# Kernel optimization log

Hardware: AMD Instinct MI355X
Metric: run time of the kernel (lower is better)

The kernel has to match this reference:

```python
"""Hybrid YOCO-style decoder trunk: gated linear attention (GLA) self-decoder layers followed by
forgetting-attention (FoX) cross-decoder layers that all read one shared K/V (plus shared forget-gate
cumulative sums) computed from the residual stream after the last GLA layer.
Each layer: macaron half-step SwiGLU -> token mixer -> half-step SwiGLU + gated per-layer input embedding,
every sub-layer wrapped in DeepNorm post-LayerNorm: x <- LN(alpha * x + sublayer(x)).

Inputs:  x (BATCH, SEQ, D_MODEL) float32, p (DEPTH, BATCH, SEQ, PLE_DIM) float32, plus weights.
Output:  (BATCH, SEQ, D_MODEL).
"""
import jax, jax.numpy as jnp
from jax import lax

D_MODEL = 1024
BATCH = 2
SEQ = 16384
DEPTH = 4

N_A = DEPTH // 2
N_B = DEPTH - N_A

GLA_HEADS = 4
GLA_KD = D_MODEL // 2
GLA_VD = D_MODEL
GLA_DK = GLA_KD // GLA_HEADS
GLA_DV = GLA_VD // GLA_HEADS
GLA_RANK = 16
GLA_TAU = 16.0
GLA_CHUNK = 64

FOX_HEADS = 16
FOX_HEAD_DIM = 64
FOX_WIDTH = FOX_HEADS * FOX_HEAD_DIM
FOX_BLOCK = 128

D_FF = 2816
PLE_DIM = 256
LN_EPS = 1e-5
DEEPNORM_ALPHA = (2 * DEPTH) ** 0.25
DEEPNORM_BETA = (8 * DEPTH) ** -0.25


def layer_norm(x, g, b):
    xf = x.astype(jnp.float32)
    mu = jnp.mean(xf, axis=-1, keepdims=True)
    var = jnp.mean(jnp.square(xf - mu), axis=-1, keepdims=True)
    return ((xf - mu) * lax.rsqrt(var + LN_EPS) * g + b).astype(x.dtype)


def swiglu(x, w_in, w_out):
    g, u = jnp.split(x @ w_in, 2, axis=-1)
    return (jax.nn.silu(g) * u) @ w_out


def _to_chunks(t, hd):
    b, s, _ = t.shape
    return t.reshape(b, s // GLA_CHUNK, GLA_CHUNK, GLA_HEADS, hd).transpose(0, 3, 1, 2, 4)


def gla_mixer(x, w_in, w_a2, b_a, gn_g, gn_b, w_o):
    """Chunked gated linear attention: S_t = diag(a_t) S_{t-1} + k_t^T v_t, o_t = q_t S_t."""
    bsz, s, _ = x.shape
    proj = x @ w_in
    q, k, v, r, a_lr = jnp.split(
        proj, [GLA_KD, 2 * GLA_KD, 2 * GLA_KD + GLA_VD, 2 * GLA_KD + 2 * GLA_VD], axis=-1)
    log_a = jax.nn.log_sigmoid((a_lr @ w_a2).astype(jnp.float32) + b_a) / GLA_TAU

    q = _to_chunks(q * (GLA_DK ** -0.5), GLA_DK)
    k = _to_chunks(k, GLA_DK)
    v = _to_chunks(v, GLA_DV)
    bcum = jnp.cumsum(_to_chunks(log_a, GLA_DK), axis=3)
    b_last = bcum[..., -1:, :]

    q_dec = q * jnp.exp(bcum)
    k_intra = k * jnp.exp(-bcum)
    k_state = k * jnp.exp(b_last - bcum)

    causal = jnp.tril(jnp.ones((GLA_CHUNK, GLA_CHUNK), dtype=bool))
    attn = jnp.einsum('bhncd,bhnsd->bhncs', q_dec, k_intra)
    attn = jnp.where(causal, attn, 0.0)
    o_intra = jnp.einsum('bhncs,bhnsv->bhncv', attn, v.astype(attn.dtype))

    def step(state, inp):
        q_c, k_c, v_c, dec_c = inp
        o_c = jnp.einsum('bhcd,bhdv->bhcv', q_c, state)
        state = state * dec_c[..., None] + jnp.einsum('bhcd,bhcv->bhdv', k_c, v_c.astype(state.dtype))
        return state, o_c

    state0 = jnp.zeros((bsz, GLA_HEADS, GLA_DK, GLA_DV), dtype=q_dec.dtype)
    xs = (jnp.moveaxis(q_dec, 2, 0), jnp.moveaxis(k_state, 2, 0),
          jnp.moveaxis(v, 2, 0), jnp.moveaxis(jnp.exp(b_last[..., 0, :]), 2, 0))
    _, o_inter = lax.scan(step, state0, xs)
    o = o_intra + jnp.moveaxis(o_inter, 0, 2)

    o = o.transpose(0, 2, 3, 1, 4).reshape(bsz, s, GLA_HEADS, GLA_DV)
    o = layer_norm(o, gn_g.reshape(GLA_HEADS, GLA_DV), gn_b.reshape(GLA_HEADS, GLA_DV))
    o = o.reshape(bsz, s, GLA_VD).astype(x.dtype) * jax.nn.silu(r)
    return o @ w_o


def fox_shared_kv(h, w_kvf, b_f):
    """Shared K, V and cumulative log forget gates for all FoX layers, from stream h."""
    bsz, s, _ = h.shape
    kvf = h @ w_kvf
    k, v, f_logit = jnp.split(kvf, [FOX_WIDTH, 2 * FOX_WIDTH], axis=-1)
    log_f = jax.nn.log_sigmoid(f_logit.astype(jnp.float32) + b_f)
    c = jnp.cumsum(log_f, axis=1).transpose(0, 2, 1)
    k = k.reshape(bsz, s, FOX_HEADS, FOX_HEAD_DIM).transpose(0, 2, 1, 3)
    v = v.reshape(bsz, s, FOX_HEADS, FOX_HEAD_DIM).transpose(0, 2, 1, 3)
    return k, v, c


def fox_mixer(x, k, v, c, w_in, w_o):
    """Forgetting attention: logit[t,s] = q_t.k_s/sqrt(d) + c_t - c_s (s <= t), softmax, output gate."""
    bsz, s, _ = x.shape
    q, g = jnp.split(x @ w_in, 2, axis=-1)
    q = (q * (FOX_HEAD_DIM ** -0.5)).reshape(bsz, s, FOX_HEADS, FOX_HEAD_DIM).transpose(0, 2, 1, 3)
    nb = s // FOX_BLOCK
    q_blocks = q.reshape(bsz, FOX_HEADS, nb, FOX_BLOCK, FOX_HEAD_DIM).transpose(2, 0, 1, 3, 4)
    c_blocks = c.reshape(bsz, FOX_HEADS, nb, FOX_BLOCK).transpose(2, 0, 1, 3)
    k_pos = jnp.arange(s)

    def one_block(args):
        qb, cb, start = args
        logits = jnp.einsum('bhqd,bhkd->bhqk', qb, k).astype(jnp.float32)
        logits = logits + cb[..., :, None] - c[:, :, None, :]
        q_pos = start + jnp.arange(FOX_BLOCK)
        logits = jnp.where(k_pos[None, :] <= q_pos[:, None], logits, -jnp.inf)
        probs = jax.nn.softmax(logits, axis=-1)
        return jnp.einsum('bhqk,bhkd->bhqd', probs.astype(v.dtype), v)

    o = lax.map(one_block, (q_blocks, c_blocks, jnp.arange(nb) * FOX_BLOCK))
    o = o.transpose(1, 0, 3, 2, 4).reshape(bsz, s, FOX_WIDTH)
    o = o * jax.nn.sigmoid(g)
    return o @ w_o


def setup_inputs(seed: int = 0) -> dict:
    key = jax.random.key(seed)
    ks = jax.random.split(key, 32)
    f32 = jnp.float32

    def nrm(k, shape, fan_in, scale=1.0):
        return jax.random.normal(k, shape, f32) * (scale * fan_in ** -0.5)

    def gain(k, shape):
        return 1.0 + 0.02 * jax.random.normal(k, shape, f32)

    def bias(k, shape):
        return 0.02 * jax.random.normal(k, shape, f32)

    gla_in_width = 2 * GLA_KD + 2 * GLA_VD + GLA_RANK
    return {
        "x": jax.random.normal(ks[0], (BATCH, SEQ, D_MODEL), f32),
        "p": jax.random.normal(ks[1], (DEPTH, BATCH, SEQ, PLE_DIM), f32),
        "ffn1_w_in": nrm(ks[2], (DEPTH, D_MODEL, 2 * D_FF), D_MODEL),
        "ffn1_w_out": nrm(ks[3], (DEPTH, D_FF, D_MODEL), D_FF, DEEPNORM_BETA),
        "ln1_g": gain(ks[4], (DEPTH, D_MODEL)),
        "ln1_b": bias(ks[5], (DEPTH, D_MODEL)),
        "gla_w_in": nrm(ks[6], (N_A, D_MODEL, gla_in_width), D_MODEL),
        "gla_w_a2": nrm(ks[7], (N_A, GLA_RANK, GLA_KD), GLA_RANK),
        "gla_b_a": bias(ks[8], (N_A, GLA_KD)),
        "gla_gn_g": gain(ks[9], (N_A, GLA_VD)),
        "gla_gn_b": bias(ks[10], (N_A, GLA_VD)),
        "gla_w_o": nrm(ks[11], (N_A, GLA_VD, D_MODEL), GLA_VD, DEEPNORM_BETA),
        "fox_w_kvf": nrm(ks[12], (D_MODEL, 2 * FOX_WIDTH + FOX_HEADS), D_MODEL),
        "fox_b_f": 2.0 + 2.0 * jax.random.uniform(ks[13], (FOX_HEADS,), f32),
        "fox_w_in": nrm(ks[14], (N_B, D_MODEL, 2 * FOX_WIDTH), D_MODEL),
        "fox_w_o": nrm(ks[15], (N_B, FOX_WIDTH, D_MODEL), FOX_WIDTH, DEEPNORM_BETA),
        "ln2_g": gain(ks[16], (DEPTH, D_MODEL)),
        "ln2_b": bias(ks[17], (DEPTH, D_MODEL)),
        "ffn2_w_in": nrm(ks[18], (DEPTH, D_MODEL, 2 * D_FF), D_MODEL),
        "ffn2_w_out": nrm(ks[19], (DEPTH, D_FF, D_MODEL), D_FF, DEEPNORM_BETA),
        "ple_w_gate": nrm(ks[20], (DEPTH, D_MODEL, D_MODEL), D_MODEL),
        "ple_w_proj": nrm(ks[21], (DEPTH, PLE_DIM, D_MODEL), PLE_DIM, DEEPNORM_BETA),
        "ln3_g": gain(ks[22], (DEPTH, D_MODEL)),
        "ln3_b": bias(ks[23], (DEPTH, D_MODEL)),
    }


def reference(x, p, ffn1_w_in, ffn1_w_out, ln1_g, ln1_b, gla_w_in, gla_w_a2, gla_b_a, gla_gn_g,
              gla_gn_b, gla_w_o, fox_w_kvf, fox_b_f, fox_w_in, fox_w_o, ln2_g, ln2_b,
              ffn2_w_in, ffn2_w_out, ple_w_gate, ple_w_proj, ln3_g, ln3_b):
    k_sh = v_sh = c_sh = None
    for i in range(DEPTH):
        if i == N_A:
            k_sh, v_sh, c_sh = fox_shared_kv(x, fox_w_kvf, fox_b_f)
        x = layer_norm(DEEPNORM_ALPHA * x + 0.5 * swiglu(x, ffn1_w_in[i], ffn1_w_out[i]),
                       ln1_g[i], ln1_b[i])
        if i < N_A:
            mix = gla_mixer(x, gla_w_in[i], gla_w_a2[i], gla_b_a[i], gla_gn_g[i], gla_gn_b[i], gla_w_o[i])
        else:
            j = i - N_A
            mix = fox_mixer(x, k_sh, v_sh, c_sh, fox_w_in[j], fox_w_o[j])
        x = layer_norm(DEEPNORM_ALPHA * x + mix, ln2_g[i], ln2_b[i])
        ple = jax.nn.sigmoid(x @ ple_w_gate[i]) * (p[i] @ ple_w_proj[i])
        x = layer_norm(DEEPNORM_ALPHA * x + 0.5 * swiglu(x, ffn2_w_in[i], ffn2_w_out[i]) + ple,
                       ln3_g[i], ln3_b[i])
    return x
```

## Files before the change

kernel.hip:

```cpp
#include <hip/hip_runtime.h>
#include <hip/hip_cooperative_groups.h>
#include <cstdio>
#include <cstdint>
namespace cg = cooperative_groups;
namespace pg8 {
#define PG8_LAS __attribute__((address_space(3)))
typedef unsigned short bf16_t;
typedef short bf16x8 __attribute__((ext_vector_type(8)));
typedef float f32x4 __attribute__((ext_vector_type(4)));
typedef unsigned u32x4 __attribute__((ext_vector_type(4)));
constexpr int BM = 256, BK = 64, HALF = 128, HTB = HALF * BK * 2  , STAGE_BYTES = 8 * HTB, NXCD = 8, WGM = 8;

__host__ __device__ __forceinline__ int lds_byte(int r, int c) { const int st = (r >> 4) * 2 + (c >> 5), rr = r & 15, cc = c & 31, ob = rr * 64 + cc * 2; return st * 1024 + (ob ^ (((ob >> 9) & 1) << 5)); }
__host__ __device__ __forceinline__ void stage_rc(int b, int& R, int& C) { const int st = b / 1024, sb = b % 1024, swz = sb ^ (((sb >> 9) & 1) << 5); R = (st >> 1) * 16 + swz / 64; C = (st & 1) * 32 + (swz % 64) / 2; }
__host__ __device__ __forceinline__ int perm32(int rho) { const int n = rho >> 4, i = rho & 15; return 8 * (i >> 2) + 4 * n + (i & 3); }

struct Unit { int pm, pn; };
struct Gemm { const bf16_t* A; const bf16_t* Bt; int M, N, K; };

struct StaticOrder {
    int nM, nN, nwg, G, c;
    __host__ __device__ void init(int M, int N, int G_, int c_) { nM = M / BM; nN = N / BM; nwg = nM * nN; G = G_; c = c_; }
    __host__ __device__ bool next(int i, Unit& u) const {
        const long L = (long)i * G + c; if (L >= nwg) return false;
        int wgid = (int)L; { const int q = nwg / NXCD, r = nwg % NXCD, xcd = wgid % NXCD, off = wgid / NXCD; wgid = (xcd < r ? xcd * (q + 1) : r * (q + 1) + (xcd - r) * q) + off; }
        const int nig = WGM * nN, gid = wgid / nig, fm = gid * WGM, gsz = (nM - fm) < WGM ? (nM - fm) : WGM;
        u.pm = fm + ((wgid % nig) % gsz); u.pn = (wgid % nig) / gsz; return true;
    }
    __device__ __forceinline__ void a_ready(const Unit&) const {}
    __device__ __forceinline__ void done(const Unit&) const {}
};

__device__ __forceinline__ unsigned cvt_pk_bf16(float lo, float hi) { unsigned r; asm volatile("v_cvt_pk_bf16_f32 %0, %1, %2" : "=v"(r) : "v"(lo), "v"(hi)); return r; }
__device__ __forceinline__ float fsigmoid(float x) { return __builtin_amdgcn_rcpf(1.f + __builtin_amdgcn_exp2f(-1.4426950408889634f * x)); }
__device__ __forceinline__ float bf_lo(unsigned w) { return __uint_as_float(w << 16); }
__device__ __forceinline__ float bf_hi(unsigned w) { return __uint_as_float(w & 0xffff0000u); }
__device__ __forceinline__ float flogsig(float z) { return fminf(z, 0.f) - __logf(1.f + __expf(-fabsf(z))); }
typedef unsigned u32x2 __attribute__((ext_vector_type(2)));
#define EPI_IDS() { int t_ = threadIdx.x; asm volatile("" : "+v"(t_)); const int l_ = t_ & 63, w_ = __builtin_amdgcn_readfirstlane(t_ >> 6); wr = w_ >> 2; wc = w_ & 3; fr = l_ & 15; fq = l_ >> 4; }


struct EpiSwiGLU {
    static constexpr bool PERM = true, AFTER_DRAIN = false;
    bf16_t* H; int ldh;
    __device__ __forceinline__ void operator()(const f32x4 (&acc)[2][2][4][2], const Unit& u, int wr, int wc, int fr, int fq) const {
        EPI_IDS();
        const int row0 = u.pm * BM + wr * 64 + fr, col0 = u.pn * HALF + wc * 32 + 8 * fq;
#pragma unroll
        for (int ai = 0; ai < 2; ++ai)
#pragma unroll
            for (int m = 0; m < 4; ++m) {
                bf16_t* p = H + (size_t)(row0 + ai * HALF + m * 16) * ldh + col0;
                const f32x4 g0 = acc[ai][0][m][0], g1 = acc[ai][0][m][1], u0 = acc[ai][1][m][0], u1 = acc[ai][1][m][1];
                float h[8];
#pragma unroll
                for (int j = 0; j < 4; ++j) { h[j] = g0[j] * fsigmoid(g0[j]) * u0[j]; h[4 + j] = g1[j] * fsigmoid(g1[j]) * u1[j]; }
                u32x4 w; w.x = cvt_pk_bf16(h[0], h[1]); w.y = cvt_pk_bf16(h[2], h[3]); w.z = cvt_pk_bf16(h[4], h[5]); w.w = cvt_pk_bf16(h[6], h[7]);
                *(u32x4*)p = w;
            }
    }
};
struct EpiRes {
    static constexpr bool PERM = false, AFTER_DRAIN = false;
    const float* base; float* out; const bf16_t* add; float alpha, s;
    __device__ __forceinline__ void operator()(const f32x4 (&acc)[2][2][4][2], const Unit& u, int wr, int wc, int fr, int fq) const {
        EPI_IDS();
        const int row0 = u.pm * BM + wr * 64 + fr, col0 = u.pn * BM + wc * 32 + 4 * fq;
#pragma unroll
        for (int ai = 0; ai < 2; ++ai)
#pragma unroll
            for (int m = 0; m < 4; ++m) {
                const size_t off = (size_t)(row0 + ai * HALF + m * 16) * 1024 + col0;
#pragma unroll
                for (int bj = 0; bj < 2; ++bj)
#pragma unroll
                    for (int n = 0; n < 2; ++n) {
                        const size_t o = off + bj * HALF + n * 16;
                        const f32x4 b = *(const f32x4*)(base + o);
                        f32x4 v = b * alpha + acc[ai][bj][m][n] * s;
                        if (add) { const u32x2 a = *(const u32x2*)(add + o); v[0] += bf_lo(a.x); v[1] += bf_hi(a.x); v[2] += bf_lo(a.y); v[3] += bf_hi(a.y); }
                        *(f32x4*)(out + o) = v;
                    }
            }
    }
};
struct EpiSplit {
    static constexpr bool PERM = true, AFTER_DRAIN = false;
    unsigned char* ar; int mode; const float* tbias;
    __device__ __forceinline__ void operator()(const f32x4 (&acc)[2][2][4][2], const Unit& u, int wr, int wc, int fr, int fq) const {
        EPI_IDS();
        const int pn = u.pn; const int row0 = u.pm * BM + wr * 64 + fr;
        const int tail_tile = (mode == 0) ? 12 : (mode == 2 ? 8 : -1);
        if (pn == tail_tile) {
            float* tail = (float*)(ar + ((mode == 0) ? (size_t)192 << 20 : (size_t)474 << 20));
            if (wc == 0 && fq < 2) {
#pragma unroll
                for (int ai = 0; ai < 2; ++ai)
#pragma unroll
                    for (int m = 0; m < 4; ++m)
#pragma unroll
                        for (int n = 0; n < 2; ++n) {
                            f32x4 v = acc[ai][0][m][n]; const int c = 8 * fq + 4 * n;
                            if (mode == 2) {
#pragma unroll
                                for (int j = 0; j < 4; ++j) v[j] = flogsig(v[j] + tbias[c + j]);
                            }
                            *(f32x4*)(tail + (size_t)(row0 + ai * HALF + m * 16) * 16 + c) = v;
                        }
            }
            return;
        }
        size_t boff; int ld, tb; float sc = 1.f;
        if (mode == 0) { if (pn < 2) { boff = 0; ld = 512; tb = 0; sc = 0.08838834764831845f; } else if (pn < 4) { boff = (size_t)32 << 20; ld = 512; tb = 2; } else if (pn < 8) { boff = (size_t)64 << 20; ld = 1024; tb = 4; } else { boff = (size_t)128 << 20; ld = 1024; tb = 8; } }
        else if (mode == 1) { boff = (size_t)280 << 20; ld = 1024; tb = 0; }
        else if (mode == 2) { if (pn < 4) { boff = (size_t)344 << 20; tb = 0; } else { boff = (size_t)408 << 20; tb = 4; } ld = 1024; }
        else { if (pn < 4) { boff = 0; tb = 0; sc = 0.125f * 1.4426950408889634f; } else { boff = (size_t)64 << 20; tb = 4; } ld = 1024; }
        bf16_t* base = (bf16_t*)(ar + boff);
        const int col0 = (pn - tb) * BM + wc * 32 + 8 * fq;
#pragma unroll
        for (int ai = 0; ai < 2; ++ai)
#pragma unroll
            for (int m = 0; m < 4; ++m) {
                bf16_t* rowp = base + (size_t)(row0 + ai * HALF + m * 16) * ld + col0;
#pragma unroll
                for (int bj = 0; bj < 2; ++bj) {
                    const f32x4 v0 = acc[ai][bj][m][0] * sc, v1 = acc[ai][bj][m][1] * sc;
                    u32x4 w; w.x = cvt_pk_bf16(v0[0], v0[1]); w.y = cvt_pk_bf16(v0[2], v0[3]); w.z = cvt_pk_bf16(v1[0], v1[1]); w.w = cvt_pk_bf16(v1[2], v1[3]);
                    *(u32x4*)(rowp + bj * HALF) = w;
                }
            }
    }
};
// ... 361 lines not shown
  }
  STEP(pB0,pB1,pA0,pA1,NT-1,false,false,false); RESC();
  { float sacc=pB0[0]+pB0[1]; _Pragma("unroll") for(int r=2;r<16;++r)sacc+=pB0[r]; _Pragma("unroll") for(int r=0;r<16;++r)sacc+=pB1[r]; l_reg+=sacc;
    pw0=(u32x4){PKW(pB0,0),PKW(pB0,2),PKW(pB0,4),PKW(pB0,6)};pw1=(u32x4){PKW(pB0,8),PKW(pB0,10),PKW(pB0,12),PKW(pB0,14)};pw2=(u32x4){PKW(pB1,0),PKW(pB1,2),PKW(pB1,4),PKW(pB1,6)};pw3=(u32x4){PKW(pB1,8),PKW(pB1,10),PKW(pB1,12),PKW(pB1,14)};
    SBAR(); pv(o,vb0+sl_cur,PAF(0),PAF(1),PAF(2),PAF(3)); }
  #undef PKW
  #undef PAF
  #undef VFR
  #undef PIN
  #undef MX3
  #undef GAPA
  #undef GAPB
  #undef EX
  #undef VRD
  #undef KRD
  #undef STEP
  #undef ENDW
  {auto rr=__builtin_amdgcn_permlane32_swap(__float_as_uint(l_reg),__float_as_uint(l_reg),false,false);l_reg=__uint_as_float(rr[0])+__uint_as_float(rr[1]);}
  if(hi==0)wsf[32+r32]=l_reg;asm volatile("s_waitcnt lgkmcnt(0)":::"memory");
  float rli[16];
  #pragma unroll
  for(int r=0;r<16;++r)rli[r]=__builtin_amdgcn_rcpf(wsf[32+crow(r,hi)]);
  bf16*Ow=O+(rowbase+q0+wid*QBLK)*DM+h*D;
  { bf16*stg=(bf16*)(shm+LDS_OST)+wid*2048;
    #pragma unroll
    for(int r=0;r<16;++r){const int orow=crow(r,hi);
      #pragma unroll
      for(int d0=0;d0<2;++d0)stg[orow*64+d0*32+r32]=__float2bfloat16(o[d0][r]*rli[r]);}
    asm volatile("s_waitcnt lgkmcnt(0)":::"memory");
    const bf16*Gw=Gt+(rowbase+q0+wid*QBLK)*DM+h*D;
    #pragma unroll
    for(int i=0;i<4;++i){const int row=i*8+(lane>>3),ch=lane&7; u32x4 v=*(const u32x4*)(stg+row*64+ch*8); const u32x4 gq=*(const u32x4*)(Gw+(long)row*DM+ch*8);
      #pragma unroll
      for(int e=0;e<4;++e){ const float o0=__uint_as_float(v[e]<<16),o1=__uint_as_float(v[e]&0xffff0000u),g0=__uint_as_float(gq[e]<<16),g1=__uint_as_float(gq[e]&0xffff0000u);
        const float s0=__builtin_amdgcn_rcpf(1.f+__builtin_amdgcn_exp2f(-1.4426950408889634f*g0)),s1=__builtin_amdgcn_rcpf(1.f+__builtin_amdgcn_exp2f(-1.4426950408889634f*g1));
        v[e]=cvtpk_s(o0*s0,o1*s1); }
      ATTN_STORE16(Ow+(long)row*DM+ch*8,v);} }
  asm volatile("s_waitcnt lgkmcnt(0)\n\ts_barrier":::"memory");
  #undef DMA_K
  #undef DMA_V
  #undef LDB
  #undef CMASK
  #undef START
  #undef RESC
  #undef ROT
}
constexpr int ATTN_LDS_BYTES=LDS_BYTES;
struct AttnTensors { const bf16* Q; const bf16* K; const bf16* V; bf16* O; const bf16* G; const float* C; float kmax; };
struct AttnUnit { int bh; int qb; };
struct StaticOrder {
  int vcu,G;
  __device__ __forceinline__ explicit StaticOrder(int grid,int block):vcu((grid%8==0)?(block%8)*(grid/8)+block/8:block),G(grid){}
  __device__ __forceinline__ bool next(int i,AttnUnit&u)const{
    if(G==256){ if(i>=8)return false; const int s=vcu&7; u.bh=vcu>>3; const int qi=i*8+((i&1)?7-s:s); u.qb=NQB-1-qi; return true; }
    const int L=i*G+vcu; if(L>=BATCH*NHEAD*NQB)return false; u.bh=L%(BATCH*NHEAD); u.qb=NQB-1-L/(BATCH*NHEAD); return true; }
  __device__ __forceinline__ void a_ready(const AttnUnit&)const{}
  __device__ __forceinline__ void done(const AttnUnit&)const{}
};
template<class Sched,int THRL=8> __device__ __forceinline__ void attn_phase(char*lds,const AttnTensors&T,const Sched&S){
  AttnUnit u;
  for(int i=0;S.next(i,u);++i){ S.a_ready(u); attn_unit<THRL>(u.bh/NHEAD,u.bh%NHEAD,u.qb,T.Q,T.K,T.V,T.O,T.G,T.C+(long)u.bh*SEQ,T.kmax,lds); S.done(u); }
}
#undef SBAR
#undef WAIT_BAR
}
#ifndef PG8_SP2
#define PG8_SP2 true
#endif
#ifndef PG8_ALIGN
#define PG8_ALIGN true
#endif
constexpr int NWAVES = 8;
constexpr int SEQL = 16384, NB = 2, M = NB * SEQL, D = 1024, FF = 2816, PLE = 256, DEPTH = 4;
constexpr int GLA_IN = 3088, GLA_INP = 3328, KVF_N = 2064, KVF_NP = 2304;
constexpr int NCH = SEQL / 64;
constexpr float LN_EPS = 1e-5f;
constexpr float DN_ALPHA = 1.681792830507429f;
constexpr size_t MiB = 1u << 20;
constexpr size_t WS_W = 1 * MiB, WS_XB = 50 * MiB, WS_AR = 114 * MiB, WS_END = (114 + 476) * MiB;
constexpr size_t OW_F1IN = 0, OW_F1OUT = 5767168, OW_F2IN = 8650752, OW_F2OUT = 14417920, OW_PG = 17301504, OW_PP = 18350080, OW_MIXIN = 18612224, OW_MIXO = 22020096, OW_KVF = 23068672;
constexpr size_t AR_H = 0, AR_PB = 176 * MiB, AR_PLE = 280 * MiB, AR_KSH = 344 * MiB, AR_VSH = 408 * MiB, AR_CSH = 472 * MiB, AR_FLOG = 474 * MiB;
constexpr size_t AR_GQ = 0, AR_GK = 32 * MiB, AR_GV = 64 * MiB, AR_GR = 128 * MiB, AR_GA = 192 * MiB, AR_GD = 194 * MiB, AR_GKT = 196 * MiB, AR_GVT = 228 * MiB, AR_GST = 292 * MiB;
constexpr size_t AR_FQ = 0, AR_FG = 64 * MiB;
constexpr int LDS_BYTES = 150016;
static_assert(attn_body::ATTN_LDS_BYTES <= LDS_BYTES && pg8::STAGE_BYTES <= LDS_BYTES, "LDS map");

#define LAS __attribute__((address_space(3)))
typedef unsigned short bf16;
typedef unsigned v4u __attribute__((ext_vector_type(4)));
typedef unsigned v2u __attribute__((ext_vector_type(2)));
typedef float f32x4 __attribute__((ext_vector_type(4)));
typedef float f32x16 __attribute__((ext_vector_type(16)));
typedef short bf16x8 __attribute__((ext_vector_type(8)));
typedef short bf16x4 __attribute__((ext_vector_type(4)));
#define LDS_WAIT() asm volatile("s_waitcnt lgkmcnt(0)" ::: "memory")
__device__ __forceinline__ unsigned pk2(float lo, float hi) { typedef float f2 __attribute__((ext_vector_type(2))); typedef __bf16 b2 __attribute__((ext_vector_type(2))); f2 v = {lo, hi}; b2 b = __builtin_convertvector(v, b2); return __builtin_bit_cast(unsigned, b); }
__device__ __forceinline__ float bflo(unsigned w) { return __uint_as_float(w << 16); }
__device__ __forceinline__ float bfhi(unsigned w) { return __uint_as_float(w & 0xffff0000u); }
template <int O> __device__ __forceinline__ float swz_xor(float v) { return __int_as_float(__builtin_amdgcn_ds_swizzle(__float_as_int(v), (O << 10) | 0x1f)); }
__device__ __forceinline__ float half_sum(float v) { auto rr = __builtin_amdgcn_permlane32_swap(__float_as_uint(v), __float_as_uint(v), false, false); return __uint_as_float(rr[0]) + __uint_as_float(rr[1]); }
__device__ __forceinline__ float half_max(float v) { auto rr = __builtin_amdgcn_permlane32_swap(__float_as_uint(v), __float_as_uint(v), false, false); return fmaxf(__uint_as_float(rr[0]), __uint_as_float(rr[1])); }
__device__ __forceinline__ float wave_sum(float v) { v += swz_xor<1>(v); v += swz_xor<2>(v); v += swz_xor<4>(v); v += swz_xor<8>(v); v += swz_xor<16>(v); return half_sum(v); }
__device__ __forceinline__ float wave_max(float v) { v = fmaxf(v, swz_xor<1>(v)); v = fmaxf(v, swz_xor<2>(v)); v = fmaxf(v, swz_xor<4>(v)); v = fmaxf(v, swz_xor<8>(v)); v = fmaxf(v, swz_xor<16>(v)); return half_max(v); }

#define XB_TMO      128
#define XB_XCNT(j)  (256  + 64 * (j))
#define XB_XSUB(j)  (1280 + 64 * (j))
#define XB_XGEN(j)  (2304 + 64 * (j))
#define XB_TOP      3328
#define XB_TOPGEN   3392
#define XCD_BAR_WORDS 3456
#define XB_SPIN_CAP (1u << 18)

__device__ __forceinline__ unsigned xb_ld(unsigned* p)              { return __hip_atomic_load(p, __ATOMIC_RELAXED, __HIP_MEMORY_SCOPE_AGENT); }
__device__ __forceinline__ unsigned xb_add(unsigned* p, unsigned v) { return __hip_atomic_fetch_add(p, v, __ATOMIC_RELAXED, __HIP_MEMORY_SCOPE_AGENT); }
__device__ __forceinline__ unsigned xb_xcc_id() { return (unsigned)__builtin_amdgcn_s_getreg((3 << 11) | 20) & 0xFu; }
#define XB_SPIN(cond, bar) do { unsigned _sp = 0; while (cond) { __builtin_amdgcn_s_sleep(1); \
    if ((++_sp & 255u) == 0u) { if (xb_ld(&(bar)[XB_TMO])) break; if (_sp > XB_SPIN_CAP) { atomicAdd(&(bar)[XB_TMO], 1u); break; } } } } while (0)

struct XcdBarrier {
    unsigned* bar; unsigned x;
    volatile LAS unsigned* st;
};

__device__ __forceinline__ XcdBarrier xcd_barrier_post(unsigned* bar, volatile LAS unsigned* st) {
    XcdBarrier b; b.bar = bar; b.x = xb_xcc_id(); b.st = st;
    if (threadIdx.x == 0) (void)xb_add(&bar[XB_XCNT(b.x)], 1u);
    return b;
}
__device__ __forceinline__ void xcd_barrier_complete(unsigned* bar, unsigned x, unsigned& nloc, unsigned& nx) {
    const unsigned G = gridDim.x * gridDim.y * gridDim.z;
    unsigned sum, cnt, mine, sp = 0u;
    for (;;) {
        sum = 0u; cnt = 0u; mine = 0u;
#pragma unroll
        for (unsigned j = 0; j < 16; ++j) { const unsigned c = xb_ld(&bar[XB_XCNT(j)]); sum += c; cnt += (c > 0u) ? 1u : 0u; mine = (j == x) ? c : mine; }
// ... 32 lines not shown
    }
    __syncthreads();
}

struct Args { const float* in[24]; float* out; unsigned char* ws; };

struct Frame {
    unsigned char* lds; unsigned char* ws; unsigned char* ar;
    int tid, lane, wave, G, gw, NGW, bx;
};

__device__ __forceinline__ void tr_item(const float* __restrict__ W, int K, int N, int nblk, bf16* __restrict__ WT, int mode, float* scr, int item, int lane) {
    const int kb = item / nblk, nb = item % nblk, k0 = 64 * kb, n0 = 32 * nb;
    const int nn = n0 + (lane & 31); const bool ok = nn < N;
#pragma unroll 8
    for (int i = 0; i < 32; ++i) { const int kk = 2 * i + (lane >> 5); scr[kk * 33 + (lane & 31)] = ok ? W[(size_t)(k0 + kk) * N + nn] : 0.f; }
    LDS_WAIT();
    const int c = lane & 7;
#pragma unroll
    for (int j = 0; j < 4; ++j) { const int n = (lane >> 3) + 8 * j; const float* s = scr + (8 * c) * 33 + n;
        v4u o; o.x = pk2(s[0 * 33], s[1 * 33]); o.y = pk2(s[2 * 33], s[3 * 33]); o.z = pk2(s[4 * 33], s[5 * 33]); o.w = pk2(s[6 * 33], s[7 * 33]);
        const int gn = n0 + n; int drow = gn;
        if (mode) drow = (gn < FF) ? (gn / 128) * 256 + (gn % 128) : ((gn - FF) / 128) * 256 + 128 + ((gn - FF) % 128);
        *(v4u*)(WT + (size_t)drow * K + k0 + 8 * c) = o; }
    LDS_WAIT();
}
__device__ __forceinline__ void convert_weights(const Frame& F, const float* w_f1in, const float* w_f2in, const float* w_f1out, const float* w_f2out, const float* w_pg, const float* w_pp, const float* w_glain, const float* w_foxin, const float* w_glao, const float* w_foxo, const float* w_kvf, int L, bool with_kvf) {
    float* scr = (float*)(F.lds + F.wave * 16384);
    bf16* Wb = (bf16*)(F.ws + WS_W);
    const int I0 = 16 * 176, I1 = 44 * 32, I4 = 16 * 32, I5 = 4 * 32, I6 = (L < 2) ? 16 * (GLA_INP / 32) : 16 * 64, I7 = 16 * 32, I8 = with_kvf ? 16 * (KVF_NP / 32) : 0;
    const int NIT = 2 * I0 + 2 * I1 + I4 + I5 + I6 + I7 + I8;
    for (int it = F.gw; it < NIT; it += F.NGW) {
        int r = it;
        if (r < I0) { tr_item(w_f1in + (size_t)L * D * 2 * FF, D, 2 * FF, 176, Wb + OW_F1IN, 1, scr, r, F.lane); continue; } r -= I0;
        if (r < I0) { tr_item(w_f2in + (size_t)L * D * 2 * FF, D, 2 * FF, 176, Wb + OW_F2IN, 1, scr, r, F.lane); continue; } r -= I0;
        if (r < I1) { tr_item(w_f1out + (size_t)L * FF * D, FF, D, 32, Wb + OW_F1OUT, 0, scr, r, F.lane); continue; } r -= I1;
        if (r < I1) { tr_item(w_f2out + (size_t)L * FF * D, FF, D, 32, Wb + OW_F2OUT, 0, scr, r, F.lane); continue; } r -= I1;
        if (r < I4) { tr_item(w_pg + (size_t)L * D * D, D, D, 32, Wb + OW_PG, 0, scr, r, F.lane); continue; } r -= I4;
        if (r < I5) { tr_item(w_pp + (size_t)L * PLE * D, PLE, D, 32, Wb + OW_PP, 0, scr, r, F.lane); continue; } r -= I5;
        if (r < I6) { if (L < 2) tr_item(w_glain + (size_t)L * D * GLA_IN, D, GLA_IN, GLA_INP / 32, Wb + OW_MIXIN, 0, scr, r, F.lane);
                      else tr_item(w_foxin + (size_t)(L - 2) * D * 2048, D, 2048, 64, Wb + OW_MIXIN, 0, scr, r, F.lane); continue; } r -= I6;
        if (r < I7) { tr_item((L < 2) ? w_glao + (size_t)L * D * D : w_foxo + (size_t)(L - 2) * D * D, D, D, 32, Wb + OW_MIXO, 0, scr, r, F.lane); continue; } r -= I7;
        tr_item(w_kvf, D, KVF_N, KVF_NP / 32, Wb + OW_KVF, 0, scr, r, F.lane);
    }
}
__device__ __forceinline__ void cvt_rows(const Frame& F, const float* __restrict__ src, bf16* __restrict__ dst, size_t n) {
    const size_t nthr = (size_t)F.G * 512, t0 = (size_t)F.bx * 512 + F.tid;
    for (size_t i = t0 * 8; i < n; i += nthr * 8) {
        const f32x4 a = *(const f32x4*)(src + i), b = *(const f32x4*)(src + i + 4);
        v4u o; o.x = pk2(a[0], a[1]); o.y = pk2(a[2], a[3]); o.z = pk2(b[0], b[1]); o.w = pk2(b[2], b[3]);
        *(v4u*)(dst + i) = o;
    }
}
__device__ __forceinline__ void ln_phase(const Frame& F, const float* __restrict__ g, const float* __restrict__ bta, float* X, bf16* XB) {
    f32x4 gv[4], bv[4];
#pragma unroll
    for (int j = 0; j < 4; ++j) { gv[j] = ((const f32x4*)g)[F.lane + 64 * j]; bv[j] = ((const f32x4*)bta)[F.lane + 64 * j]; }
    for (int m = F.gw; m < M; m += F.NGW) {
        f32x4* xr = (f32x4*)(X + (size_t)m * D) + F.lane;
        f32x4 v[4]; float s = 0.f;
#pragma unroll
        for (int j = 0; j < 4; ++j) { v[j] = xr[64 * j]; s += (v[j][0] + v[j][1]) + (v[j][2] + v[j][3]); }
        const float mean = wave_sum(s) * (1.f / D); float s2 = 0.f;
#pragma unroll
        for (int j = 0; j < 4; ++j) { v[j] = v[j] - mean; s2 += (v[j][0] * v[j][0] + v[j][1] * v[j][1]) + (v[j][2] * v[j][2] + v[j][3] * v[j][3]); }
        const float rstd = 1.f / sqrtf(wave_sum(s2) * (1.f / D) + LN_EPS);
        v2u* o8 = (v2u*)(XB + (size_t)m * D) + F.lane;
#pragma unroll
        for (int j = 0; j < 4; ++j) { const f32x4 y = v[j] * rstd * gv[j] + bv[j]; xr[64 * j] = y; v2u w; w.x = pk2(y[0], y[1]); w.y = pk2(y[2], y[3]); o8[64 * j] = w; }
    }
}
__device__ __forceinline__ void cumsum_phase(const Frame& F, const float* __restrict__ flog, float* __restrict__ cs) {
    float* sh = (float*)F.lds;
    for (int u = F.bx; u < NB * 16; u += F.G) {
        const int b = u >> 4, h = u & 15; const float* src = flog + ((size_t)b * SEQL + (size_t)F.tid * 32) * 16 + h;
        float tot = 0.f;
#pragma unroll 8
        for (int i = 0; i < 32; ++i) tot += src[i * 16];
        __syncthreads();
        sh[F.tid] = tot;
        __syncthreads();
        float pre = 0.f;
        for (int i = 0; i < F.tid; ++i) pre += sh[i];
        float* dst = cs + (size_t)u * SEQL + F.tid * 32;
#pragma unroll 8
        for (int i = 0; i < 32; ++i) { pre += src[i * 16]; dst[i] = pre; }
    }
}
__device__ __forceinline__ void kmax_phase(const Frame& F, const bf16* __restrict__ KS, unsigned* cell) {
    float mx = 0.f;
    for (int m = F.gw; m < M; m += F.NGW) {
        const v4u a = *(const v4u*)(KS + (size_t)m * D + F.lane * 16), b = *(const v4u*)(KS + (size_t)m * D + F.lane * 16 + 8);
        float ss = 0.f;
#pragma unroll
        for (int e = 0; e < 4; ++e) { const float x0 = bflo(a[e]), x1 = bfhi(a[e]), y0 = bflo(b[e]), y1 = bfhi(b[e]); ss += x0 * x0 + x1 * x1 + y0 * y0 + y1 * y1; }
        ss += swz_xor<1>(ss); ss += swz_xor<2>(ss);
        mx = fmaxf(mx, ss);
    }
    mx = wave_max(mx);
    if (F.lane == 0) atomicMax(cell, __float_as_uint(mx));
}
__device__ __forceinline__ unsigned f2bf1(float x) { return pk2(x, 0.f) & 0xffffu; }
#define MFMA32(a, b, c) __builtin_amdgcn_mfma_f32_32x32x16_bf16((a), (b), (c), 0, 0, 0)
#define MFMA16(a, b, c) __builtin_amdgcn_mfma_f32_16x16x32_bf16((a), (b), (c), 0, 0, 0)
__device__ __forceinline__ void gla_prep(const Frame& F, const float* __restrict__ wa2, const float* __restrict__ ba) {
    bf16* GQ = (bf16*)(F.ar + AR_GQ); bf16* GK = (bf16*)(F.ar + AR_GK); const bf16* GV = (const bf16*)(F.ar + AR_GV); const float* GA = (const float*)(F.ar + AR_GA);
    float* GD = (float*)(F.ar + AR_GD); bf16* GKT = (bf16*)(F.ar + AR_GKT); bf16* GVT = (bf16*)(F.ar + AR_GVT);
    float* sa = (float*)F.lds; bf16* sv = (bf16*)(F.lds + 4096);
    const int j = F.tid;
    float w[16];
#pragma unroll
    for (int m = 0; m < 16; ++m) w[m] = wa2[m * 512 + j];
    const float bj = ba[j];
    for (int cu = F.bx; cu < NB * NCH; cu += F.G) {
        const size_t m0 = (size_t)cu * 64;
        __syncthreads();
        if (F.tid < 256) ((f32x4*)sa)[F.tid] = ((const f32x4*)(GA + m0 * 16))[F.tid];
        __syncthreads();
        float cum = 0.f; unsigned kt[32];
#pragma unroll
        for (int r = 0; r < 64; ++r) {
            const f32x4 a0 = ((const f32x4*)sa)[r * 4], a1 = ((const f32x4*)sa)[r * 4 + 1], a2 = ((const f32x4*)sa)[r * 4 + 2], a3 = ((const f32x4*)sa)[r * 4 + 3];
// ... 155 lines not shown
        }
    }
    if (blockIdx.x == 0) for (int i = threadIdx.x; i < XCD_BAR_WORDS; i += NWAVES * 64) ((unsigned*)(a.ws + 4096))[i] = 0u;
#define TAB(i) (tab[(i)])
    convert_weights(F, a.in[2], a.in[18], a.in[3], a.in[19], a.in[20], a.in[21], a.in[6], a.in[14], a.in[11], a.in[15], a.in[12], 0, true);
    cvt_rows(F, a.in[0], (bf16*)(a.ws + WS_XB), (size_t)M * D);
    grid.sync();

    volatile int* const ctl = (volatile int*)(lds_raw + LDS_BYTES - 16);
    volatile LAS unsigned* const bst = (volatile LAS unsigned*)((LAS unsigned char*)lds_raw + LDS_BYTES - 32);
    if (threadIdx.x == 0) { ctl[0] = 0; bst[0] = 0u; bst[1] = 0u; }
    __syncthreads();
    (void)xcd_barrier_post((unsigned*)(a.ws + 4096), bst);
    for (;;) {
        {
            const int step = __builtin_amdgcn_readfirstlane(ctl[0]);
            if (step >= 49) break;
            const int L = (step < 13) ? 0 : (step < 26 ? 1 : (step < 38 ? 2 : 3));
            const int st = step - ((L == 0) ? 0 : (L == 1 ? 13 : (L == 2 ? 26 : 38)));
            const unsigned long long prog = (L < 2) ? 0xCBA9876543210ull : (L == 2 ? 0xCBA987FE210Dull : 0xCBA987FE210ull);
            const int code = (int)((prog >> (4 * st)) & 15ull);
#define STEP_FRAME() \
            const unsigned char* ka = (const unsigned char*)__builtin_amdgcn_kernarg_segment_ptr(); \
            unsigned char* ws = *(unsigned char* const volatile*)(ka + 25 * 8); float* X = *(float* const volatile*)(ka + 24 * 8); \
            F.lds = lds_raw; F.ws = ws; F.ar = ws + WS_AR; \
            { int t_ = threadIdx.x, b_ = blockIdx.x, g_ = gridDim.x; asm volatile("" : "+v"(t_), "+s"(b_), "+s"(g_)); F.tid = t_; F.bx = b_; F.G = g_; } \
            F.lane = F.tid & 63; F.wave = __builtin_amdgcn_readfirstlane(F.tid >> 6); \
            F.gw = F.bx * NWAVES + F.wave; F.NGW = F.G * NWAVES; \
            LAS unsigned char* lds3 = (LAS unsigned char*)lds_raw; \
            const float** const tab = (const float**)(ws + 64); \
            bf16* const Wb = (bf16*)(ws + WS_W); bf16* const XB = (bf16*)(ws + WS_XB); bf16* const HB = (bf16*)(F.ar + AR_H); bf16* const PB = (bf16*)(F.ar + AR_PB); bf16* const PLEB = (bf16*)(F.ar + AR_PLE); \
            bf16* const KSH = (bf16*)(F.ar + AR_KSH); bf16* const VSH = (bf16*)(F.ar + AR_VSH); float* const CSH = (float*)(F.ar + AR_CSH); float* const FLOG = (float*)(F.ar + AR_FLOG); \
            (void)lds3; (void)tab; (void)Wb; (void)XB; (void)HB; (void)PB; (void)PLEB; (void)KSH; (void)VSH; (void)CSH; (void)FLOG; (void)X;
            switch (code) {
#ifndef NO_SWIGLU
            case 0: case 10: { STEP_FRAME()
#ifndef NO_PLE
                if (code == 10) {
                    pg8::Gemm g{XB, Wb + OW_PG, M, D, D}; pg8::StaticOrder S; S.init(M, D, F.G, F.bx);
                    pg8::EpiPle E{PLEB};
                    pg8::gemm_phase<pg8::EpiPle, pg8::StaticOrder, PG8_ALIGN, PG8_SP2>(lds3, g, S, E);
                }
#endif
                pg8::Gemm g{XB, Wb + (code == 0 ? OW_F1IN : OW_F2IN), M, 2 * FF, D}; pg8::StaticOrder S; S.init(M, 2 * FF, F.G, F.bx);
                pg8::EpiSwiGLU E{HB, FF};
#ifdef PROBE_DOUBLE_SWIGLU
                for (int rep_ = 0; rep_ < 2; ++rep_)
#endif
                pg8::gemm_phase<pg8::EpiSwiGLU, pg8::StaticOrder, PG8_ALIGN, PG8_SP2>(lds3, g, S, E);
            } break;
#endif
#ifndef NO_RES
            case 1: case 7: case 11: { STEP_FRAME()
                const bf16* A = (code == 7) ? ((L < 2) ? (const bf16*)(F.ar + AR_GV) : (const bf16*)(F.ar + AR_FQ)) : HB;
                const bf16* Wt = Wb + (code == 1 ? OW_F1OUT : (code == 7 ? OW_MIXO : OW_F2OUT));
                const int K = (code == 7) ? D : FF;
                const float* base = (L == 0 && code == 1) ? TAB(0) : X;
                pg8::Gemm g{A, Wt, M, D, K}; pg8::StaticOrder S; S.init(M, D, F.G, F.bx);
                pg8::EpiRes E{base, X, (code == 11) ? PLEB : nullptr, DN_ALPHA, (code == 7) ? 1.f : 0.5f};
                pg8::gemm_phase<pg8::EpiRes, pg8::StaticOrder, PG8_ALIGN, PG8_SP2>(lds3, g, S, E);
            } break;
#endif
#ifndef NO_LN
            case 2: case 8: case 12: { STEP_FRAME()
                const int gi = (code == 2) ? 4 : (code == 8 ? 16 : 22);
                ln_phase(F, TAB(gi) + L * D, TAB(gi + 1) + L * D, X, XB);
                if (code == 2 && L == 2) { cumsum_phase(F, FLOG, CSH); kmax_phase(F, KSH, (unsigned*)(ws + 1024)); }
                if (code == 8) cvt_rows(F, TAB(1) + (size_t)L * M * PLE, PB, (size_t)M * PLE);
                if (code == 12 && L + 1 < DEPTH) convert_weights(F, TAB(2), TAB(18), TAB(3), TAB(19), TAB(20), TAB(21), TAB(6), TAB(14), TAB(11), TAB(15), TAB(12), L + 1, false);
            } break;
#endif
#ifndef NO_SPLIT
            case 3: case 9: case 13: case 14: { STEP_FRAME()
                const int mode = (code == 3) ? 0 : (code == 9 ? 1 : (code == 13 ? 2 : 3));
                const pg8::Gemm g{(code == 9) ? PB : XB, Wb + (code == 9 ? OW_PP : (code == 13 ? OW_KVF : OW_MIXIN)), M, (code == 3) ? GLA_INP : (code == 9 ? D : (code == 13 ? KVF_NP : 2048)), (code == 9) ? PLE : D};
                const pg8::EpiSplit E{F.ar, mode, TAB(13)};
                pg8::StaticOrder S; S.init(g.M, g.N, F.G, F.bx);
                pg8::gemm_phase<pg8::EpiSplit, pg8::StaticOrder, PG8_ALIGN, PG8_SP2>(lds3, g, S, E);
            } break;
#endif
#ifndef NO_PREP
            case 4: { STEP_FRAME() gla_prep(F, TAB(7) + (size_t)L * 16 * 512, TAB(8) + L * 512); } break;
#endif
#ifndef NO_SCAN
            case 5: { STEP_FRAME() gla_scan(F);
#ifdef PROBE_DOUBLE_SCAN
                gla_scan(F);
#endif
            } break;
#endif
#ifndef NO_OUT
            case 6: { STEP_FRAME() gla_out(F, TAB(9) + L * D, TAB(10) + L * D);
#ifdef PROBE_DOUBLE_OUT
                gla_out(F, TAB(9) + L * D, TAB(10) + L * D);
#endif
            } break;
#endif
#ifndef NO_ATTN
            case 15: { STEP_FRAME()
                const attn_body::AttnTensors AT{(const attn_body::bf16*)(F.ar + AR_FQ), (const attn_body::bf16*)KSH, (const attn_body::bf16*)VSH, (attn_body::bf16*)(F.ar + AR_FQ),
                                                (const attn_body::bf16*)(F.ar + AR_FG), CSH, sqrtf(*(const float*)(ws + 1024))};
                const attn_body::StaticOrder S((int)F.G, F.bx);
                attn_body::attn_phase<attn_body::StaticOrder>((char*)lds_raw, AT, S);
            } break;
#endif
            default: break;
            }
        }
        if (threadIdx.x == 0) ctl[0] = ctl[0] + 1;
#ifdef USE_CG_SYNC
        grid.sync();
#else
        { const unsigned char* ka2 = (const unsigned char*)__builtin_amdgcn_kernarg_segment_ptr();
          XcdBarrier xb; xb.bar = (unsigned*)(*(unsigned char* const volatile*)(ka2 + 25 * 8) + 4096); xb.x = xb_xcc_id(); xb.st = (volatile LAS unsigned*)((LAS unsigned char*)lds_raw + LDS_BYTES - 32);
          xcd_barrier(xb); }
#endif
#ifdef PROBE_DOUBLE_SYNC
        grid.sync(); grid.sync(); grid.sync(); grid.sync();
#endif
    }
}

extern "C" void kernel_launch(void* const* d_in, const int* in_sizes, int n_in, void* d_out, int out_size, void* d_ws, size_t ws_size, hipStream_t stream) {
    static int grid = 0;
    if (grid == 0) {
        if (n_in != 24 || out_size != M * D || ws_size < WS_END) { fprintf(stderr, "kernel_launch: unexpected shapes (n_in %d, out %d, ws %zu)\n", n_in, out_size, ws_size); grid = -1; return; }
        int dev = 0, cus = 0, per_cu = 0;
        if (hipGetDevice(&dev) != hipSuccess || hipDeviceGetAttribute(&cus, hipDeviceAttributeMultiprocessorCount, dev) != hipSuccess) { grid = -1; return; }
        if (hipFuncSetAttribute((const void*)yoco_fwd, hipFuncAttributeMaxDynamicSharedMemorySize, LDS_BYTES) != hipSuccess) { fprintf(stderr, "kernel_launch: hipFuncSetAttribute failed\n"); grid = -1; return; }
        if (hipOccupancyMaxActiveBlocksPerMultiprocessor(&per_cu, (const void*)yoco_fwd, NWAVES * 64, LDS_BYTES) != hipSuccess || per_cu < 1) per_cu = 1;
        (void)hipGetLastError();
        grid = cus * per_cu;
    }
    if (grid < 0) return;
    Args a{};
    for (int i = 0; i < 24; ++i) a.in[i] = (const float*)d_in[i];
    a.out = (float*)d_out; a.ws = (unsigned char*)d_ws;
    void* args[] = {&a};
    const hipError_t e = hipLaunchCooperativeKernel((const void*)yoco_fwd, dim3(grid), dim3(NWAVES * 64), args, LDS_BYTES, stream);
    if (e != hipSuccess) fprintf(stderr, "kernel_launch: cooperative launch failed: %s (grid %d)\n", hipGetErrorString(e), grid);
}
```

Measured before the change: 8.967 ms.

## Defer LayerNorm application into residual GEMM epilogue and reschedule attention units

The LayerNorm phase now stores per-row mean and rstd and writes only the bf16 normalized activations, with the fp32 residual written only for the final layer. The next residual GEMM epilogue re-applies the normalization to the fp32 base using the stored stats plus gain and bias. This removes one fp32 row write per LN phase and adds software prefetching of the next row in the LN loop. The attention output also moves to a separate buffer so it no longer overwrites Q, and the 256-block attention schedule rotates heads across iterations to spread the load. In exchange, the epilogue does extra gain/bias loads and arithmetic, and correctness depends on every consumer of the fp32 residual tolerating the un-normalized values.

Result: faster. 8.684 ms (-3.2%).

```diff
diff --git a/kernel.hip b/kernel.hip
--- a/kernel.hip
+++ b/kernel.hip
@@ -37,6 +37,7 @@
 __device__ __forceinline__ float bf_hi(unsigned w) { return __uint_as_float(w & 0xffff0000u); }
 __device__ __forceinline__ float flogsig(float z) { return fminf(z, 0.f) - __logf(1.f + __expf(-fabsf(z))); }
 typedef unsigned u32x2 __attribute__((ext_vector_type(2)));
+typedef float f32x2 __attribute__((ext_vector_type(2)));
 #define EPI_IDS() { int t_ = threadIdx.x; asm volatile("" : "+v"(t_)); const int l_ = t_ & 63, w_ = __builtin_amdgcn_readfirstlane(t_ >> 6); wr = w_ >> 2; wc = w_ & 3; fr = l_ & 15; fq = l_ >> 4; }
 
 
@@ -62,7 +63,7 @@
 };
 struct EpiRes {
     static constexpr bool PERM = false, AFTER_DRAIN = false;
-    const float* base; float* out; const bf16_t* add; float alpha, s;
+    const float* base; float* out; const bf16_t* add; float alpha, s; const float* st; const float* g; const float* b;
     __device__ __forceinline__ void operator()(const f32x4 (&acc)[2][2][4][2], const Unit& u, int wr, int wc, int fr, int fq) const {
         EPI_IDS();
         const int row0 = u.pm * BM + wr * 64 + fr, col0 = u.pn * BM + wc * 32 + 4 * fq;
@@ -70,14 +71,18 @@
         for (int ai = 0; ai < 2; ++ai)
 #pragma unroll
             for (int m = 0; m < 4; ++m) {
-                const size_t off = (size_t)(row0 + ai * HALF + m * 16) * 1024 + col0;
+                const int row = row0 + ai * HALF + m * 16;
+                const size_t off = (size_t)row * 1024 + col0;
+                float mean = 0.f, rstd = 1.f;
+                if (st) { const f32x2 sv = *(const f32x2*)(st + 2 * row); mean = sv.x; rstd = sv.y; }
 #pragma unroll
                 for (int bj = 0; bj < 2; ++bj)
 #pragma unroll
                     for (int n = 0; n < 2; ++n) {
                         const size_t o = off + bj * HALF + n * 16;
-                        const f32x4 b = *(const f32x4*)(base + o);
-                        f32x4 v = b * alpha + acc[ai][bj][m][n] * s;
+                        f32x4 x = *(const f32x4*)(base + o);
+                        if (st) { const int c = col0 + bj * HALF + n * 16; const f32x4 gg = *(const f32x4*)(g + c), bb = *(const f32x4*)(b + c); x = (x - mean) * rstd * gg + bb; }
+                        f32x4 v = x * alpha + acc[ai][bj][m][n] * s;
                         if (add) { const u32x2 a = *(const u32x2*)(add + o); v[0] += bf_lo(a.x); v[1] += bf_hi(a.x); v[2] += bf_lo(a.y); v[3] += bf_hi(a.y); }
                         *(f32x4*)(out + o) = v;
                     }
@@ -545,7 +550,7 @@
   int vcu,G;
   __device__ __forceinline__ explicit StaticOrder(int grid,int block):vcu((grid%8==0)?(block%8)*(grid/8)+block/8:block),G(grid){}
   __device__ __forceinline__ bool next(int i,AttnUnit&u)const{
-    if(G==256){ if(i>=8)return false; const int s=vcu&7; u.bh=vcu>>3; const int qi=i*8+((i&1)?7-s:s); u.qb=NQB-1-qi; return true; }
+    if(G==256){ if(i>=8)return false; u.bh=(vcu+5*i)&31; const int s=vcu>>5; const int qi=i*8+((i&1)?7-s:s); u.qb=NQB-1-qi; return true; }
     const int L=i*G+vcu; if(L>=BATCH*NHEAD*NQB)return false; u.bh=L%(BATCH*NHEAD); u.qb=NQB-1-L/(BATCH*NHEAD); return true; }
   __device__ __forceinline__ void a_ready(const AttnUnit&)const{}
   __device__ __forceinline__ void done(const AttnUnit&)const{}
@@ -574,7 +579,7 @@
 constexpr size_t OW_F1IN = 0, OW_F1OUT = 5767168, OW_F2IN = 8650752, OW_F2OUT = 14417920, OW_PG = 17301504, OW_PP = 18350080, OW_MIXIN = 18612224, OW_MIXO = 22020096, OW_KVF = 23068672;
 constexpr size_t AR_H = 0, AR_PB = 176 * MiB, AR_PLE = 280 * MiB, AR_KSH = 344 * MiB, AR_VSH = 408 * MiB, AR_CSH = 472 * MiB, AR_FLOG = 474 * MiB;
 constexpr size_t AR_GQ = 0, AR_GK = 32 * MiB, AR_GV = 64 * MiB, AR_GR = 128 * MiB, AR_GA = 192 * MiB, AR_GD = 194 * MiB, AR_GKT = 196 * MiB, AR_GVT = 228 * MiB, AR_GST = 292 * MiB;
-constexpr size_t AR_FQ = 0, AR_FG = 64 * MiB;
+constexpr size_t AR_FQ = 0, AR_FG = 64 * MiB, AR_FO = 128 * MiB;
 constexpr int LDS_BYTES = 150016;
 static_assert(attn_body::ATTN_LDS_BYTES <= LDS_BYTES && pg8::STAGE_BYTES <= LDS_BYTES, "LDS map");
 
@@ -713,22 +718,36 @@
         *(v4u*)(dst + i) = o;
     }
 }
-__device__ __forceinline__ void ln_phase(const Frame& F, const float* __restrict__ g, const float* __restrict__ bta, float* X, bf16* XB) {
+__device__ __forceinline__ void ln_phase(const Frame& F, const float* __restrict__ g, const float* __restrict__ bta, float* X, bf16* XB, float* ST, bool write_x) {
     f32x4 gv[4], bv[4];
 #pragma unroll
     for (int j = 0; j < 4; ++j) { gv[j] = ((const f32x4*)g)[F.lane + 64 * j]; bv[j] = ((const f32x4*)bta)[F.lane + 64 * j]; }
-    for (int m = F.gw; m < M; m += F.NGW) {
-        f32x4* xr = (f32x4*)(X + (size_t)m * D) + F.lane;
-        f32x4 v[4]; float s = 0.f;
-#pragma unroll
-        for (int j = 0; j < 4; ++j) { v[j] = xr[64 * j]; s += (v[j][0] + v[j][1]) + (v[j][2] + v[j][3]); }
+    f32x4 v[4], vn[4];
+    int m = F.gw;
+    if (m < M) {
+#pragma unroll
+        for (int j = 0; j < 4; ++j) v[j] = ((const f32x4*)(X + (size_t)m * D) + F.lane)[64 * j];
+    }
+    for (; m < M; m += F.NGW) {
+        const int mn = m + F.NGW;
+        if (mn < M) {
+#pragma unroll
+            for (int j = 0; j < 4; ++j) vn[j] = ((const f32x4*)(X + (size_t)mn * D) + F.lane)[64 * j];
+        }
+        float s = 0.f;
+#pragma unroll
+        for (int j = 0; j < 4; ++j) s += (v[j][0] + v[j][1]) + (v[j][2] + v[j][3]);
         const float mean = wave_sum(s) * (1.f / D); float s2 = 0.f;
 #pragma unroll
         for (int j = 0; j < 4; ++j) { v[j] = v[j] - mean; s2 += (v[j][0] * v[j][0] + v[j][1] * v[j][1]) + (v[j][2] * v[j][2] + v[j][3] * v[j][3]); }
         const float rstd = 1.f / sqrtf(wave_sum(s2) * (1.f / D) + LN_EPS);
+        if (F.lane == 0) { ST[2 * m] = mean; ST[2 * m + 1] = rstd; }
+        f32x4* xr = (f32x4*)(X + (size_t)m * D) + F.lane;
         v2u* o8 = (v2u*)(XB + (size_t)m * D) + F.lane;
 #pragma unroll
-        for (int j = 0; j < 4; ++j) { const f32x4 y = v[j] * rstd * gv[j] + bv[j]; xr[64 * j] = y; v2u w; w.x = pk2(y[0], y[1]); w.y = pk2(y[2], y[3]); o8[64 * j] = w; }
+        for (int j = 0; j < 4; ++j) { const f32x4 y = v[j] * rstd * gv[j] + bv[j]; if (write_x) xr[64 * j] = y; else { v2u w; w.x = pk2(y[0], y[1]); w.y = pk2(y[2], y[3]); o8[64 * j] = w; } }
+#pragma unroll
+        for (int j = 0; j < 4; ++j) v[j] = vn[j];
     }
 }
 __device__ __forceinline__ void cumsum_phase(const Frame& F, const float* __restrict__ flog, float* __restrict__ cs) {
@@ -990,19 +1009,22 @@
 #endif
 #ifndef NO_RES
             case 1: case 7: case 11: { STEP_FRAME()
-                const bf16* A = (code == 7) ? ((L < 2) ? (const bf16*)(F.ar + AR_GV) : (const bf16*)(F.ar + AR_FQ)) : HB;
+                const bf16* A = (code == 7) ? ((L < 2) ? (const bf16*)(F.ar + AR_GV) : (const bf16*)(F.ar + AR_FO)) : HB;
                 const bf16* Wt = Wb + (code == 1 ? OW_F1OUT : (code == 7 ? OW_MIXO : OW_F2OUT));
                 const int K = (code == 7) ? D : FF;
-                const float* base = (L == 0 && code == 1) ? TAB(0) : X;
+                const bool first = (L == 0 && code == 1);
+                const float* base = first ? TAB(0) : X;
+                const int gi = (code == 7) ? 4 : (code == 11 ? 16 : 22); const int Lg = (code == 1) ? L - 1 : L;
+                const float* lg = first ? nullptr : TAB(gi) + Lg * D; const float* lb = first ? nullptr : TAB(gi + 1) + Lg * D;
                 pg8::Gemm g{A, Wt, M, D, K}; pg8::StaticOrder S; S.init(M, D, F.G, F.bx);
-                pg8::EpiRes E{base, X, (code == 11) ? PLEB : nullptr, DN_ALPHA, (code == 7) ? 1.f : 0.5f};
+                pg8::EpiRes E{base, X, (code == 11) ? PLEB : nullptr, DN_ALPHA, (code == 7) ? 1.f : 0.5f, first ? nullptr : (const float*)(ws + 65536), lg, lb};
                 pg8::gemm_phase<pg8::EpiRes, pg8::StaticOrder, PG8_ALIGN, PG8_SP2>(lds3, g, S, E);
             } break;
 #endif
 #ifndef NO_LN
             case 2: case 8: case 12: { STEP_FRAME()
                 const int gi = (code == 2) ? 4 : (code == 8 ? 16 : 22);
-                ln_phase(F, TAB(gi) + L * D, TAB(gi + 1) + L * D, X, XB);
+                ln_phase(F, TAB(gi) + L * D, TAB(gi + 1) + L * D, X, XB, (float*)(ws + 65536), code == 12 && L == DEPTH - 1);
                 if (code == 2 && L == 2) { cumsum_phase(F, FLOG, CSH); kmax_phase(F, KSH, (unsigned*)(ws + 1024)); }
                 if (code == 8) cvt_rows(F, TAB(1) + (size_t)L * M * PLE, PB, (size_t)M * PLE);
                 if (code == 12 && L + 1 < DEPTH) convert_weights(F, TAB(2), TAB(18), TAB(3), TAB(19), TAB(20), TAB(21), TAB(6), TAB(14), TAB(11), TAB(15), TAB(12), L + 1, false);
@@ -1036,10 +1058,13 @@
 #endif
 #ifndef NO_ATTN
             case 15: { STEP_FRAME()
-                const attn_body::AttnTensors AT{(const attn_body::bf16*)(F.ar + AR_FQ), (const attn_body::bf16*)KSH, (const attn_body::bf16*)VSH, (attn_body::bf16*)(F.ar + AR_FQ),
+                const attn_body::AttnTensors AT{(const attn_body::bf16*)(F.ar + AR_FQ), (const attn_body::bf16*)KSH, (const attn_body::bf16*)VSH, (attn_body::bf16*)(F.ar + AR_FO),
                                                 (const attn_body::bf16*)(F.ar + AR_FG), CSH, sqrtf(*(const float*)(ws + 1024))};
                 const attn_body::StaticOrder S((int)F.G, F.bx);
                 attn_body::attn_phase<attn_body::StaticOrder>((char*)lds_raw, AT, S);
+#ifdef PROBE_DOUBLE_ATTN
+                attn_body::attn_phase<attn_body::StaticOrder>((char*)lds_raw, AT, S);
+#endif
             } break;
 #endif
             default: break;
@@ -1051,11 +1076,13 @@
 #else
         { const unsigned char* ka2 = (const unsigned char*)__builtin_amdgcn_kernarg_segment_ptr();
           XcdBarrier xb; xb.bar = (unsigned*)(*(unsigned char* const volatile*)(ka2 + 25 * 8) + 4096); xb.x = xb_xcc_id(); xb.st = (volatile LAS unsigned*)((LAS unsigned char*)lds_raw + LDS_BYTES - 32);
-          xcd_barrier(xb); }
-#endif
+          xcd_barrier(xb);
 #ifdef PROBE_DOUBLE_SYNC
-        grid.sync(); grid.sync(); grid.sync(); grid.sync();
-#endif
+          xcd_barrier(xb); xcd_barrier(xb); xcd_barrier(xb); xcd_barrier(xb);
+#endif
+          }
+#endif
+
     }
 }
 
```
